# Optimization experiments

Measured on AMD Instinct MI355X. Metric: run time of the kernel, lower is better.

Reference implementation:

```python
import math
import jax, jax.numpy as jnp
from jax import lax
import numpy as np

D_MODEL = 1024
BATCH = 16
SEQ = 256
DEPTH = 2
DEC_BATCH = 4
DEC_SEQ = 1024
PAST_LEN = 512

GRID_W = 64
MIX_W = D_MODEL // 2
N_RET_HEADS = 4
RET_DK = MIX_W // N_RET_HEADS
RET_DV = MIX_W // N_RET_HEADS
RET_CHUNK = 128
SSM_CH = MIX_W
SSM_GROUP = 16
SSM_GROUPS = SSM_CH // SSM_GROUP
SSM_STATE = 64
NA_HEADS = 8
NA_HEAD_DIM = MIX_W // NA_HEADS
NA_KR = 8
NA_KW = 16
N_BRANCH = 3
D_FF = ((8 * D_MODEL // 3 + 127) // 128) * 128
ROPE_BASE = 10000.0
LN_EPS = 1e-5
NEG_INF = -1e30
DEEPNORM_ALPHA = (2 * DEPTH) ** 0.25
DEEPNORM_BETA = (8 * DEPTH) ** -0.25
IN_SPLITS = (MIX_W, MIX_W, MIX_W, MIX_W, SSM_CH, MIX_W, MIX_W, MIX_W, N_BRANCH * D_MODEL)
IN_COLS = sum(IN_SPLITS)


def _layer_norm(x, g, b):
    xf = x.astype(jnp.float32)
    mu = jnp.mean(xf, -1, keepdims=True)
    var = jnp.mean(jnp.square(xf - mu), -1, keepdims=True)
    return ((xf - mu) * lax.rsqrt(var + LN_EPS) * g.astype(jnp.float32) + b.astype(jnp.float32)).astype(x.dtype)


def _head_norm(o):
    mu = jnp.mean(o, -1, keepdims=True)
    var = jnp.mean(jnp.square(o - mu), -1, keepdims=True)
    return (o - mu) * lax.rsqrt(var + LN_EPS)


def _ada(cond, w_ada, b_ada):
    p = jax.nn.silu(cond) @ w_ada + b_ada
    return jnp.split(p[:, None, :], 6, axis=-1)


def _split_in(h, w_in):
    z = h @ w_in
    cuts = [int(o) for o in np.cumsum(IN_SPLITS)[:-1]]
    return jnp.split(z, cuts, axis=-1)


def _axial_rope(x):
    B, L, H, Dh = x.shape
    pos = jnp.arange(L)
    row = (pos // GRID_W).astype(jnp.float32)
    col = (pos % GRID_W).astype(jnp.float32)
    half = Dh // 2
    quarter = half // 2
    inv_freq = ROPE_BASE ** (-jnp.arange(quarter, dtype=jnp.float32) / quarter)

    def rot(xa, p):
        ang = p[:, None] * inv_freq[None, :]
        cos = jnp.cos(ang)[None, :, None, :]
        sin = jnp.sin(ang)[None, :, None, :]
        x1, x2 = xa[..., :quarter], xa[..., quarter:]
        return jnp.concatenate([x1 * cos - x2 * sin, x1 * sin + x2 * cos], -1)

    xf = x.astype(jnp.float32)
    return jnp.concatenate([rot(xf[..., :half], row), rot(xf[..., half:], col)], -1)


def _retention_scan(q, k, v, s0, log_gamma):
    B, L, H, DK = q.shape
    DV = v.shape[-1]
    C = RET_CHUNK
    n = L // C
    idx = jnp.arange(C, dtype=jnp.float32)
    diff = idx[:, None] - idx[None, :]
    inner_decay = jnp.where(diff >= 0, jnp.exp(log_gamma[:, None, None] * jnp.maximum(diff, 0.0)), 0.0)
    q_decay = jnp.exp(log_gamma[:, None] * (idx + 1.0)).T[None, :, :, None]
    k_decay = jnp.exp(log_gamma[:, None] * (C - 1.0 - idx)).T[None, :, :, None]
    chunk_decay = jnp.exp(log_gamma * C)[None, :, None, None]
    qc = q.reshape(B, n, C, H, DK).swapaxes(0, 1)
    kc = k.reshape(B, n, C, H, DK).swapaxes(0, 1)
    vc = v.reshape(B, n, C, H, DV).swapaxes(0, 1)

    def step(s, inp):
        qi, ki, vi = inp
        att = jnp.einsum('bqhd,bkhd->bhqk', qi, ki) * inner_decay[None]
        o = jnp.einsum('bhqk,bkhe->bqhe', att, vi)
        o = o + jnp.einsum('bqhd,bhde->bqhe', qi, s) * q_decay
        s = s * chunk_decay + jnp.einsum('bkhd,bkhe->bhde', ki * k_decay, vi)
        return s, o

    s, o = lax.scan(step, s0, (qc, kc, vc))
    return o.swapaxes(0, 1).reshape(B, L, H, DV), s


def _retention(q, k, v, g, s0, decay_logit):
    B, L = q.shape[:2]
    log_gamma = jax.nn.log_sigmoid(decay_logit.astype(jnp.float32))
    k = k * RET_DK ** -0.5
    s0 = s0.astype(jnp.float32)
    o_f, s_f = _retention_scan(q, k, v, s0[:, 0], log_gamma[0])
    o_b, s_b = _retention_scan(q[:, ::-1], k[:, ::-1], v[:, ::-1], s0[:, 1], log_gamma[1])
    o = _head_norm(o_f + o_b[:, ::-1]).reshape(B, L, MIX_W)
    out = o * jax.nn.silu(g.astype(jnp.float32))
    return out.astype(g.dtype), jnp.stack([s_f, s_b], axis=1)


def _complex_scan(bu, a_bar, h0):
    bu = bu.at[:, 0].add(a_bar * h0)
    a = jnp.broadcast_to(a_bar, bu.shape)

    def combine(e1, e2):
        a1, b1 = e1
        a2, b2 = e2
        return a1 * a2, a2 * b1 + b2

    _, xs = lax.associative_scan(combine, (a, bu), axis=1)
    return xs


def _s5(u, h0, a_re, a_im, log_dt, b_re, b_im, c_re, c_im, d_skip, w_glu):
    f32 = jnp.float32
    B, L, _ = u.shape
    uf = u.astype(f32)
    ug = uf.reshape(B, L, SSM_GROUPS, SSM_GROUP).astype(jnp.complex64)
    lam = lax.complex(jnp.minimum(a_re.astype(f32), -1e-4), a_im.astype(f32))
    dt = jnp.exp(log_dt.astype(f32))[..., None]
    a_bar = jnp.exp(lam * dt)
    b = lax.complex(b_re.astype(f32), b_im.astype(f32))
    b_bar = ((a_bar - 1.0) / lam)[..., None] * b[None]
    c = lax.complex(c_re.astype(f32), c_im.astype(f32))
    h0c = lax.complex(h0[..., 0].astype(f32), h0[..., 1].astype(f32))
    y = d_skip.astype(f32) * uf
    finals = []
    for di in range(2):
        ud = ug if di == 0 else ug[:, ::-1]
        bu = jnp.einsum('blgc,gpc->blgp', ud, b_bar[di])
        xs = _complex_scan(bu, a_bar[di], h0c[:, di])
        yd = jnp.einsum('blgp,gcp->blgc', xs, c[di]).real
        if di == 1:
            yd = yd[:, ::-1]
        y = y + yd.reshape(B, L, SSM_CH)
        finals.append(xs[:, -1])
    y = jax.nn.gelu(y)
    y = y * jax.nn.sigmoid(y @ w_glu.astype(f32))
    fin = jnp.stack(finals, axis=1)
    return y.astype(u.dtype), jnp.stack([fin.real, fin.imag], axis=-1)


def _context_attention(q, k, v):
    s = jnp.einsum('bqhd,bkhd->bhqk', q, k).astype(jnp.float32) * NA_HEAD_DIM ** -0.5
    p = jax.nn.softmax(s, axis=-1).astype(v.dtype)
    return jnp.einsum('bhqk,bkhd->bqhd', p, v)


def _neighbourhood_attention(q, k, v, k_ctx, v_ctx, rpb):
    B, L, H, Dh = q.shape
    rows = L // GRID_W
    kr = min(NA_KR, rows)
    ncb = GRID_W // NA_KW
    span = 2 * NA_KW
    r = jnp.arange(rows)
    key_rows = jnp.clip(r - kr // 2, 0, rows - kr)[:, None] + jnp.arange(kr)[None, :]
    qcol = jnp.arange(GRID_W).reshape(ncb, NA_KW)
    win_start = jnp.clip(qcol - NA_KW // 2, 0, GRID_W - NA_KW)
    blk_start = jnp.clip(jnp.arange(ncb) * NA_KW - NA_KW // 2, 0, GRID_W - span)
    key_cols = blk_start[:, None] + jnp.arange(span)[None, :]
    ridx = key_rows[:, None, :, None]
    cidx = key_cols[None, :, None, :]
    kb = k.reshape(B, rows, GRID_W, H, Dh)[:, ridx, cidx]
    vb = v.reshape(B, rows, GRID_W, H, Dh)[:, ridx, cidx]
    qb = q.reshape(B, rows, ncb, NA_KW, H, Dh)
    scale = Dh ** -0.5
    s_loc = jnp.einsum('brjqhd,brjkshd->bhrjqks', qb, kb).astype(jnp.float32) * scale
    kc = key_cols[:, None, :]
    valid = (kc >= win_start[:, :, None]) & (kc < win_start[:, :, None] + NA_KW)
    roff = key_rows - r[:, None] + NA_KR - 1
    coff = jnp.clip(kc - qcol[:, :, None] + NA_KW - 1, 0, 2 * NA_KW - 2)
    bias = rpb.astype(jnp.float32)[:, roff[:, None, None, :, None], coff[None, :, :, None, :]]
    s_loc = jnp.where(valid[None, None, None, :, :, None, :], s_loc + bias[None], NEG_INF)
    n_loc = kr * span
    s_loc = s_loc.reshape(B, H, rows, ncb, NA_KW, n_loc)
    s_ctx = jnp.einsum('brjqhd,bchd->bhrjqc', qb, k_ctx).astype(jnp.float32) * scale
    p = jax.nn.softmax(jnp.concatenate([s_loc, s_ctx], axis=-1), axis=-1).astype(v.dtype)
    p_loc = p[..., :n_loc].reshape(B, H, rows, ncb, NA_KW, kr, span)
    out = (jnp.einsum('bhrjqks,brjkshd->brjqhd', p_loc, vb)
           + jnp.einsum('bhrjqc,bchd->brjqhd', p[..., n_loc:], v_ctx))
    return out.reshape(B, L, H * Dh)


def _merge_branches(r_out, s_out, n_out, gates, w_branch, w_o):
    g = jax.nn.sigmoid(gates.astype(jnp.float32)).astype(r_out.dtype)
    ga, gb, gc = jnp.split(g, 3, axis=-1)
    merged = ga * (r_out @ w_branch[0]) + gb * (s_out @ w_branch[1]) + gc * (n_out @ w_branch[2])
    return merged @ w_o


def _conv_ffn(h, w_up, conv_w, conv_b, w_down):
    z = h @ w_up
    zp = jnp.pad(z, ((0, 0), (1, 1), (0, 0)))
    z = zp[:, :-2] * conv_w[0] + zp[:, 1:-1] * conv_w[1] + zp[:, 2:] * conv_w[2] + conv_b
    a, b = jnp.split(z, 2, axis=-1)
    return (jax.nn.gelu(a) * b) @ w_down


def _s5_call(su, h0, lw):
    return _s5(su, h0, lw['ssm_a_re'], lw['ssm_a_im'], lw['ssm_log_dt'], lw['ssm_b_re'], lw['ssm_b_im'],
               lw['ssm_c_re'], lw['ssm_c_im'], lw['ssm_d'], lw['ssm_w_glu'])


def _context_mixer(h, lw):
    B, L, _ = h.shape
    f32 = jnp.float32
    rq, rk, rv, rg, su, nq, nk, nv, gates = _split_in(h, lw['w_in'])
    rq = rq.reshape(B, L, N_RET_HEADS, RET_DK).astype(f32)
    rk = rk.reshape(B, L, N_RET_HEADS, RET_DK).astype(f32)
    rv = rv.reshape(B, L, N_RET_HEADS, RET_DV).astype(f32)
    zero_ret = jnp.zeros((B, 2, N_RET_HEADS, RET_DK, RET_DV), f32)
    r_out, ret_state = _retention(rq, rk, rv, rg, zero_ret, lw['ret_decay'])
    zero_ssm = jnp.zeros((B, 2, SSM_GROUPS, SSM_STATE, 2), f32)
    s_out, ssm_state = _s5_call(su, zero_ssm, lw)
    nq = nq.reshape(B, L, NA_HEADS, NA_HEAD_DIM)
# ... rest of the reference not shown
```

## Files before the change

kernel.hip:

```cpp
#include <hip/hip_runtime.h>
#include <hip/hip_cooperative_groups.h>
#include <cstdio>
namespace cg = cooperative_groups;

#ifndef SINGLE_LAUNCH
#define SINGLE_LAUNCH 1
#endif

typedef __attribute__((ext_vector_type(8))) short s8v;
typedef __attribute__((ext_vector_type(4))) float f4v;
typedef __attribute__((ext_vector_type(16))) float f16v;
typedef unsigned short u16;
typedef __attribute__((ext_vector_type(4))) unsigned u4v;
__device__ __forceinline__ s8v bc8(u4v x) { return __builtin_bit_cast(s8v, x); }


#define TALL 8192
#define TCTX 4096
#define ALPHA 1.41421356237309515f
#define LNEPS 1e-5f
#define VTR_LAT 2097152
#define NVT_LAT 2097152
#define OUT_SRET 8388608
#define OUT_SSSM 12582912
#define OUT_CK 12845056
#define OUT_CV 17039360
#define WT_IN 0
#define WT_GLU (WT_IN + 7168 * 1024)
#define WT_BR (WT_GLU + 512 * 512)
#define WT_O (WT_BR + 3 * 1024 * 512)
#define WT_UP (WT_O + 1024 * 1024)
#define WT_DOWN (WT_UP + 5632 * 1024)
#define WT_LAYER ((size_t)(WT_DOWN + 1024 * 2816))

struct Params {
  const float *x_prompt, *x_sample, *state_ret, *state_ssm, *cache_k, *cache_v, *c, *c_ctx;
  const float *w_ada, *b_ada, *w_in, *ret_decay, *a_re, *a_im, *log_dt, *b_re, *b_im, *c_re, *c_im;
  const float *ssm_d, *w_glu, *rpb, *w_branch, *w_o, *ln1_g, *ln1_b, *w_up, *conv_w, *conv_b, *w_down, *ln2_g, *ln2_b;
  float* out;
  char* ws;
};

typedef __bf16 bf2v __attribute__((ext_vector_type(2)));
typedef float fl2v __attribute__((ext_vector_type(2)));
__device__ __forceinline__ unsigned pack2(float a, float b) {
  fl2v f = {a, b};
  bf2v h = __builtin_convertvector(f, bf2v);
  return __builtin_bit_cast(unsigned, h);
}
__device__ __forceinline__ u16 f2bf(float f) { return (u16)(pack2(f, 0.f) & 0xffffu); }

constexpr size_t al256(size_t x) { return (x + 255) & ~(size_t)255; }
constexpr size_t EB = (size_t)TALL * 512 * 2;
constexpr size_t OFF_mod = 0;
constexpr size_t OFF_stats = OFF_mod + al256(2 * 5 * 6144 * 4);
constexpr size_t OFF_bar = OFF_stats + al256(2 * 2 * TALL * 2 * 4);
constexpr size_t ZERO_BYTES = OFF_bar + al256(3456 * 4);
constexpr size_t OFF_ropetab = ZERO_BYTES;
constexpr size_t OFF_abar = OFF_ropetab + al256(64 * 32 * 2 * 4);
constexpr size_t OFF_bbarT = OFF_abar + al256(2 * 2 * 32 * 64 * 2 * 4);
constexpr size_t OFF_cmT = OFF_bbarT + al256(2 * 2 * 32 * 128 * 16 * 2);
constexpr size_t OFF_CK = OFF_cmT + al256(2 * 2 * 32 * 16 * 128 * 2);
constexpr size_t OFF_CVt = OFF_CK + al256((size_t)2 * 4 * 512 * 512 * 2);
constexpr size_t OFF_S0t = OFF_CVt + al256((size_t)2 * 4 * 512 * 512 * 2);
constexpr size_t OFF_Wt = OFF_S0t + al256((size_t)2 * 4 * 2 * 4 * 128 * 128 * 2);
constexpr size_t OFF_REGION = OFF_Wt + al256(2 * WT_LAYER * 2);
constexpr size_t OFF_z2 = OFF_REGION;
constexpr size_t OFF_act = OFF_z2 + (size_t)TALL * 5632 * 2;
constexpr size_t OFF_pre1 = OFF_act + (size_t)TALL * 2816 * 2;
constexpr size_t WS_TOTAL = OFF_pre1 + (size_t)TALL * 1024 * 4;
constexpr size_t OFF_K = OFF_pre1;
constexpr size_t OFF_VtR = OFF_K + EB;
constexpr size_t OFF_NQ = OFF_VtR + EB;
constexpr size_t OFF_NK = OFF_NQ + EB;
constexpr size_t OFF_GT = OFF_REGION;
constexpr size_t OFF_rout = OFF_GT + (size_t)TALL * 3072 * 2;
constexpr size_t OFF_nout = OFF_rout + EB;
constexpr size_t OFF_YD = OFF_nout + EB;
constexpr size_t OFF_merged = OFF_YD;
constexpr size_t OFF_Q = OFF_YD + 2 * EB;
constexpr size_t OFF_sout = OFF_Q;
constexpr size_t OFF_KtR = OFF_Q + EB;
constexpr size_t OFF_G = OFF_KtR + EB / 2;
constexpr size_t OFF_SU = OFF_G + EB;
constexpr size_t OFF_NVt = OFF_SU + EB;
constexpr size_t OFF_h1 = OFF_NVt + EB;
constexpr size_t OFF_h2 = OFF_act;
static_assert(OFF_h1 + 2 * EB <= OFF_pre1, "mixer buffers overflow the z2+act area");
#define WS_h1 ((u16*)(p.ws + OFF_h1))
#define WS_h2 ((u16*)(p.ws + OFF_h2))
#define WS_mod ((float*)(p.ws + OFF_mod))
#define WS_stats ((float*)(p.ws + OFF_stats))
#define WS_ropetab ((float*)(p.ws + OFF_ropetab))
#define WS_abar ((float*)(p.ws + OFF_abar))
#define WS_pre1 ((float*)(p.ws + OFF_pre1))
#define WS_bbarT ((u16*)(p.ws + OFF_bbarT))
#define WS_cmT ((u16*)(p.ws + OFF_cmT))
#define WS_CK ((u16*)(p.ws + OFF_CK))
#define WS_CVt ((u16*)(p.ws + OFF_CVt))
#define WS_S0t ((u16*)(p.ws + OFF_S0t))
#define WS_Wt ((u16*)(p.ws + OFF_Wt))
#define WS_Q ((u16*)(p.ws + OFF_Q))
#define WS_K ((u16*)(p.ws + OFF_K))
#define WS_VtR ((u16*)(p.ws + OFF_VtR))
#define WS_KtR ((u16*)(p.ws + OFF_KtR))
#define WS_G ((u16*)(p.ws + OFF_G))
#define WS_SU ((u16*)(p.ws + OFF_SU))
#define WS_NQ ((u16*)(p.ws + OFF_NQ))
#define WS_NK ((u16*)(p.ws + OFF_NK))
#define WS_NVt ((u16*)(p.ws + OFF_NVt))
#define WS_GT ((u16*)(p.ws + OFF_GT))
#define WS_rout ((u16*)(p.ws + OFF_rout))
#define WS_sout ((u16*)(p.ws + OFF_sout))
#define WS_nout ((u16*)(p.ws + OFF_nout))
#define WS_YD ((u16*)(p.ws + OFF_YD))
#define WS_merged ((u16*)(p.ws + OFF_merged))
#define WS_z2 ((u16*)(p.ws + OFF_z2))
#define WS_act ((u16*)(p.ws + OFF_act))

__device__ __forceinline__ float bf2f(unsigned h) { return __uint_as_float((h & 0xffffu) << 16); }
__device__ __forceinline__ float bflo(unsigned w) { return __uint_as_float(w << 16); }
__device__ __forceinline__ float bfhi(unsigned w) { return __uint_as_float(w & 0xffff0000u); }
__device__ __forceinline__ float sigmoidf_(float x) { return 1.f / (1.f + __expf(-x)); }
__device__ __forceinline__ float siluf_(float x) { return x / (1.f + __expf(-x)); }
__device__ __forceinline__ float geluf_(float x) {
  float u = 0.7978845608028654f * (x + 0.044715f * x * x * x);
  float e = __expf(2.f * u);
  float t = 1.f - 2.f / (e + 1.f);
  return 0.5f * x * (1.f + t);
}
__device__ __forceinline__ f16v zero16() {
  return (f16v){0.f, 0.f, 0.f, 0.f, 0.f, 0.f, 0.f, 0.f, 0.f, 0.f, 0.f, 0.f, 0.f, 0.f, 0.f, 0.f};
}
__device__ __forceinline__ int ltid() { int t = threadIdx.x; asm volatile("" : "+v"(t)); return t; }
__device__ __forceinline__ int cond_of_row(int row) { return row < TCTX ? 0 : 1 + ((row - TCTX) >> 10); }

struct AArgs {
  const u16* A16; int lda;
  const float* A32lo; const float* A32hi;
  const float* stats;
  const float* lng; const float* lnb;
  const float* sc; const float* sh;
  const u16* SU; const u16* YD0; const u16* YD1; const float* dsk;
};

#define GST 72
#define LDS_GEMM (2 * 2 * 128 * GST * 2)
#define LDS_BYTES LDS_GEMM

template <int AMODE>
__device__ __forceinline__ void gemm_mainloop(char* smem, const AArgs& a, const u16* __restrict__ Bt, int ldb, int K,
                                              int m0, int n0, f16v (&acc)[2][2]) {
  u16* As = (u16*)smem;
  u16* Bs = As + 2 * 128 * GST;
  const int tid = ltid(), lane = tid & 63, wave = tid >> 6;
  const int wm = wave >> 1, wn = wave & 1;
  const int crow = tid >> 3, cch = tid & 7;
  const int frow = tid >> 4, fch = tid & 15;
  float rs[8], nm[8];
  const float* srow0 = nullptr;
  const float *gsc = nullptr, *gsh = nullptr;
  __syncthreads();
  if constexpr (AMODE == 1) {
    const int ci = cond_of_row(m0);
    gsc = a.sc + ci * 6144; gsh = a.sh + ci * 6144;
#pragma unroll
    for (int i = 0; i < 8; ++i) {
      rs[i] = 1.f; nm[i] = 0.f;
      if (a.stats) {
        const int row = m0 + frow + 16 * i;
        const float s = a.stats[row * 2], q = a.stats[row * 2 + 1];
        const float mu = s * (1.f / 1024.f);
        const float var = q * (1.f / 1024.f) - mu * mu;
        rs[i] = rsqrtf(fmaxf(var, 0.f) + LNEPS);
        nm[i] = -mu * rs[i];
      }
    }
    const int row0 = m0 + frow;
    srow0 = (row0 < TCTX ? a.A32lo + (size_t)row0 * 1024 : a.A32hi + (size_t)(row0 - TCTX) * 1024) + fch * 4;
  }
  acc[0][0] = zero16(); acc[0][1] = zero16(); acc[1][0] = zero16(); acc[1][1] = zero16();

  u4v ra[12], rb[4];
  float4 q0, q1, q2, q3;
  q0 = q1 = q3 = make_float4(0.f, 0.f, 0.f, 0.f); q2 = make_float4(1.f, 1.f, 1.f, 1.f);
  const u16* brow = Bt + (size_t)(n0 + crow) * ldb + cch * 8;
  auto issue = [&](int kt) {
    if constexpr (AMODE == 1) {
      const int k = kt * 64 + fch * 4;
      q0 = *(const float4*)(gsc + k); q1 = *(const float4*)(gsh + k);
      if (a.lng) { q2 = *(const float4*)(a.lng + k); q3 = *(const float4*)(a.lnb + k); }
    } else if constexpr (AMODE == 2) {
      const int k0 = kt * 64 + cch * 8;
      q0 = *(const float4*)(a.dsk + k0); q1 = *(const float4*)(a.dsk + k0 + 4);
    }
    if constexpr (AMODE == 0) {
      const u16* ap = a.A16 + (size_t)(m0 + crow) * a.lda + kt * 64 + cch * 8;
#pragma unroll
      for (int i = 0; i < 4; ++i) ra[i] = *(const u4v*)(ap + (size_t)(32 * i) * a.lda);
    } else if constexpr (AMODE == 1) {
#pragma unroll
      for (int i = 0; i < 8; ++i) ra[i] = *(const u4v*)(srow0 + (size_t)(16 * i) * 1024 + kt * 64);
    } else {
      const size_t o = (size_t)(m0 + crow) * 512 + kt * 64 + cch * 8;
#pragma unroll
      for (int i = 0; i < 4; ++i) {
        ra[i] = *(const u4v*)(a.SU + o + (size_t)(32 * i) * 512);
        ra[4 + i] = *(const u4v*)(a.YD0 + o + (size_t)(32 * i) * 512);
        ra[8 + i] = *(const u4v*)(a.YD1 + o + (size_t)(32 * i) * 512);
      }
// ... 736 lines not shown
  }
  u4v cfrag[4];
#pragma unroll
  for (int ks = 0; ks < 4; ++ks) cfrag[ks] = *(const u4v*)(WS_cmT + ((size_t)tg * 16 + l15) * 128 + ks * 32 + g4 * 8);
  float xr = 0.f, xi = 0.f;
  if (latent) {
    const float* h0 = p.state_ssm + ((size_t)(((b * 2 + l) * 2 + dir) * 32 + g) * 64 + lane) * 2;
    xr = h0[0]; xi = h0[1];
  }
  u16* yd = WS_YD + (size_t)dir * TALL * 512;
  __syncthreads();
  const int nsub = L >> 4;
  u4v afn = (u4v){0u, 0u, 0u, 0u};
  if (g4 < 2) {
    const int pos = dir == 0 ? l15 : L - 1 - l15;
    afn = *(const u4v*)(WS_SU + (size_t)(tokbase + pos) * 512 + g * 16 + g4 * 8);
  }
#pragma unroll 1
  for (int sub = 0; sub < nsub; ++sub) {
    const u4v af = afn;
    if (g4 < 2 && sub + 1 < nsub) {
      const int tau = (sub + 1) * 16 + l15;
      const int pos = dir == 0 ? tau : L - 1 - tau;
      afn = *(const u4v*)(WS_SU + (size_t)(tokbase + pos) * 512 + g * 16 + g4 * 8);
    }
#pragma unroll
    for (int nt = 0; nt < 8; ++nt) {
      f4v c = (f4v){0.f, 0.f, 0.f, 0.f};
      c = __builtin_amdgcn_mfma_f32_16x16x32_bf16(bc8(af), bc8(bfrag[nt]), c, 0, 0, 0);
#pragma unroll
      for (int r = 0; r < 4; ++r) buf[(g4 * 4 + r) * 132 + nt * 16 + l15] = c[r];
    }
    __builtin_amdgcn_wave_barrier();
#pragma unroll
    for (int i = 0; i < 16; ++i) {
      const float bur = buf[i * 132 + lane], bui = buf[i * 132 + 64 + lane];
      const float nr = ar * xr - ai * xi + bur;
      const float ni = ar * xi + ai * xr + bui;
      xr = nr; xi = ni;
      buf[i * 132 + lane] = xr;
      buf[i * 132 + 64 + lane] = xi;
    }
    __builtin_amdgcn_wave_barrier();
    f4v y = (f4v){0.f, 0.f, 0.f, 0.f};
#pragma unroll
    for (int ks = 0; ks < 4; ++ks) {
      const float* bp = buf + l15 * 132 + ks * 32 + g4 * 8;
      float4 v0 = *(const float4*)(bp), v1 = *(const float4*)(bp + 4);
      const u4v xa = (u4v){pack2(v0.x, v0.y), pack2(v0.z, v0.w), pack2(v1.x, v1.y), pack2(v1.z, v1.w)};
      y = __builtin_amdgcn_mfma_f32_16x16x32_bf16(bc8(xa), bc8(cfrag[ks]), y, 0, 0, 0);
    }
#pragma unroll
    for (int r = 0; r < 4; ++r) {
      const int tau = sub * 16 + g4 * 4 + r;
      const int pos = dir == 0 ? tau : L - 1 - tau;
      yd[(size_t)(tokbase + pos) * 512 + g * 16 + l15] = f2bf(y[r]);
    }
    __builtin_amdgcn_wave_barrier();
  }
  if (!latent) {
    float* o = p.out + OUT_SSSM + ((size_t)(((b * 2 + l) * 2 + dir) * 32 + g) * 64 + lane) * 2;
    o[0] = xr; o[1] = xi;
  }
}

#define MX_S5 320
#define MX_RET 512
#define MX_NA 512
#define MX_CA 512
#define MX_RS 128
#define MX_ITEMS (MX_S5 + MX_RET + MX_NA + MX_CA + MX_RS)
__device__ __forceinline__ void mixer_item(const Params& p, char* smem, int l, int item) {
  if (item < 64) { s5_item(p, smem, l, item); return; }
  item -= 64;
  if (item < 256) { attn_item<128, 0>(p, smem, l, item); return; }
  item -= 256;
  if (item < 512) { attn_item<64, 2>(p, smem, l, item); return; }
  item -= 512;
  if (item < 256) { s5_item(p, smem, l, 64 + item); return; }
  item -= 256;
  if (item < 256) { attn_item<128, 0>(p, smem, l, 256 + item); return; }
  item -= 256;
  if (item < 512) { attn_item<64, 1>(p, smem, l, item); return; }
  item -= 512;
  retstate_item(p, l, item);
}

__device__ __forceinline__ void p3a_item(const Params& p, char* smem, int l, int item) {
  const int mt = item & 63, nt = item >> 6;
  const int m0 = mt * 128, n0 = nt * 128;
  const int tid = ltid(), lane = tid & 63, wave = tid >> 6, wm = wave >> 1, wn = wave & 1;
  AArgs a{};
  a.SU = WS_SU; a.YD0 = WS_YD; a.YD1 = WS_YD + (size_t)TALL * 512; a.dsk = p.ssm_d + l * 512;
  f16v acc[2][2];
  gemm_mainloop<2>(smem, a, WS_Wt + WT_LAYER * l + WT_GLU, 512, 512, m0, n0, acc);
#pragma unroll
  for (int mi = 0; mi < 2; ++mi)
#pragma unroll
    for (int reg = 0; reg < 16; ++reg) {
      const int row = EPI_ROW(mi, reg);
#pragma unroll
      for (int ni = 0; ni < 2; ++ni) {
        const int col = EPI_COL(ni);
        const size_t off = (size_t)row * 512 + col;
        float y = geluf_(a.dsk[col] * bf2f(WS_SU[off]) + bf2f(a.YD0[off]) + bf2f(a.YD1[off]));
        WS_sout[off] = f2bf(y * sigmoidf_(acc[mi][ni][reg]));
      }
    }
}

__device__ __forceinline__ void p3b_item(const Params& p, char* smem, int l, int item) {
  const int mt = item & 63, nt = item >> 6;
  const int m0 = mt * 128, n0 = nt * 128;
  const int tid = ltid(), lane = tid & 63, wave = tid >> 6, wm = wave >> 1, wn = wave & 1;
  int nbr = 3;
  asm volatile("" : "+s"(nbr));
#pragma unroll 1
  for (int br = 0; br < nbr; ++br) {
    const u16* Abr = br == 0 ? WS_rout : (br == 1 ? WS_sout : WS_nout);
    f16v acc[2][2];
    gemm_mainloop0(smem, Abr, 512, WS_Wt + WT_LAYER * l + WT_BR + (size_t)br * 512 * 1024, 512, 512, m0, n0, acc);
    u16* Cs = (u16*)smem;
    {
      const int rl0 = wm * 64 + 4 * (lane >> 5), cl0 = wn * 64 + (lane & 31);
#pragma unroll
      for (int mi = 0; mi < 2; ++mi)
#pragma unroll
        for (int reg = 0; reg < 16; ++reg) {
          const int rl = rl0 + mi * 32 + (reg & 3) + 8 * (reg >> 2);
          Cs[rl * CST + cl0] = f2bf(acc[mi][0][reg]);
          Cs[rl * CST + cl0 + 32] = f2bf(acc[mi][1][reg]);
        }
    }
    __syncthreads();
    int tl = tid;
    asm volatile("" : "+v"(tl));
#pragma unroll
    for (int i = 0; i < 8; ++i) {
      const int c = tl + 256 * i, r = c >> 4, ch = c & 15;
      const u4v av = *(const u4v*)(Cs + r * CST + ch * 8);
      const u4v gv = *(const u4v*)(WS_GT + (size_t)(m0 + r) * 3072 + br * 1024 + n0 + ch * 8);
      u16* mp = WS_merged + (size_t)(m0 + r) * 1024 + n0 + ch * 8;
      u4v mv = (u4v){0u, 0u, 0u, 0u};
      if (br > 0) mv = *(const u4v*)mp;
      u4v ov;
#pragma unroll
      for (int j = 0; j < 4; ++j)
        ov[j] = pack2(fmaf(bflo(gv[j]), bflo(av[j]), bflo(mv[j])), fmaf(bfhi(gv[j]), bfhi(av[j]), bfhi(mv[j])));
      *(u4v*)mp = ov;
    }
  }
}

__device__ __forceinline__ void p3c_item(const Params& p, char* smem, int l, int item, bool do_stats = true) {
  const int mt = item & 63, nt = item >> 6;
  const int m0 = mt * 128, n0 = nt * 128;
  const int tid = ltid(), lane = tid & 63, wave = tid >> 6, wm = wave >> 1, wn = wave & 1;
  f16v acc[2][2];
  gemm_mainloop0(smem, WS_merged, 1024, WS_Wt + WT_LAYER * l + WT_O, 1024, 1024, m0, n0, acc);
  const int ci = cond_of_row(m0);
  const float* g1 = WS_mod + (l * 5 + ci) * 6144 + 2048;
  float* st1 = WS_stats + (size_t)(l * 2 + 0) * TALL * 2;
  const float* st2p = WS_stats + (size_t)(0 * 2 + 1) * TALL * 2;
  const int c0 = EPI_COL(0), c1 = EPI_COL(1);
  const float g1a = g1[c0], g1b = g1[c1];
  float lga = 1.f, lgb = 1.f, lba = 0.f, lbb = 0.f;
  if (l == 1) { lga = p.ln2_g[c0]; lgb = p.ln2_g[c1]; lba = p.ln2_b[c0]; lbb = p.ln2_b[c1]; }
#pragma unroll
  for (int mi = 0; mi < 2; ++mi)
#pragma unroll
    for (int reg = 0; reg < 16; ++reg) {
      const int row = EPI_ROW(mi, reg);
      float xa, xb;
      if (l == 0) {
        const float* xr = row < TCTX ? p.x_prompt + (size_t)row * 1024 : p.x_sample + (size_t)(row - TCTX) * 1024;
        xa = xr[c0]; xb = xr[c1];
      } else {
        const float s = st2p[row * 2], q = st2p[row * 2 + 1];
        const float mu = s * (1.f / 1024.f);
        const float rstd = rsqrtf(fmaxf(q * (1.f / 1024.f) - mu * mu, 0.f) + LNEPS);
        xa = (p.out[(size_t)row * 1024 + c0] - mu) * rstd * lga + lba;
        xb = (p.out[(size_t)row * 1024 + c1] - mu) * rstd * lgb + lbb;
      }
      const float va = ALPHA * xa + g1a * acc[mi][0][reg];
      const float vb = ALPHA * xb + g1b * acc[mi][1][reg];
      WS_pre1[(size_t)row * 1024 + c0] = va;
      WS_pre1[(size_t)row * 1024 + c1] = vb;
      if (do_stats) stats_accum(st1, row, va, vb, lane);
    }
}

__device__ __forceinline__ void p4_item(const Params& p, char* smem, int l, int item) {
  const int mt = item & 63, nt = item >> 6;
  const int m0 = mt * 128, n0 = nt * 128;
  const int tid = ltid(), lane = tid & 63, wave = tid >> 6, wm = wave >> 1, wn = wave & 1;
  f16v acc[2][2];
  gemm_mainloop0(smem, WS_h2, 1024, WS_Wt + WT_LAYER * l + WT_UP, 1024, 1024, m0, n0, acc);
  u16* Cs = (u16*)smem;
  const int rl0 = wm * 64 + 4 * (lane >> 5), cl0 = wn * 64 + (lane & 31);
#pragma unroll
  for (int mi = 0; mi < 2; ++mi)
#pragma unroll
    for (int reg = 0; reg < 16; ++reg) {
      const int rl = rl0 + mi * 32 + (reg & 3) + 8 * (reg >> 2);
      Cs[rl * CST + cl0] = f2bf(acc[mi][0][reg]);
      Cs[rl * CST + cl0 + 32] = f2bf(acc[mi][1][reg]);
    }
  __syncthreads();
  cs_store(Cs, WS_z2 + (size_t)m0 * 5632 + n0, 5632, tid);
}

__device__ __forceinline__ void p4b_item(const Params& p, int l, int item) {
  const int tid = ltid();
  if (tid >= 176) return;
  const int rb = item >> 1, hf = item & 1;
  const int j0 = (hf * 176 + tid) * 8;
  const float* cw = p.conv_w + (size_t)l * 3 * 5632;
  const float* cb = p.conv_b + (size_t)l * 5632;
  float wa[3][8], wb[3][8], ba[8], bb[8];
#pragma unroll
  for (int t = 0; t < 3; ++t)
#pragma unroll
    for (int h = 0; h < 2; ++h) {
      const float4 x = *(const float4*)(cw + t * 5632 + j0 + 4 * h), y = *(const float4*)(cw + t * 5632 + 2816 + j0 + 4 * h);
      wa[t][4 * h] = x.x; wa[t][4 * h + 1] = x.y; wa[t][4 * h + 2] = x.z; wa[t][4 * h + 3] = x.w;
      wb[t][4 * h] = y.x; wb[t][4 * h + 1] = y.y; wb[t][4 * h + 2] = y.z; wb[t][4 * h + 3] = y.w;
    }
#pragma unroll
  for (int h = 0; h < 2; ++h) {
    const float4 x = *(const float4*)(cb + j0 + 4 * h), y = *(const float4*)(cb + 2816 + j0 + 4 * h);
    ba[4 * h] = x.x; ba[4 * h + 1] = x.y; ba[4 * h + 2] = x.z; ba[4 * h + 3] = x.w;
    bb[4 * h] = y.x; bb[4 * h + 1] = y.y; bb[4 * h + 2] = y.z; bb[4 * h + 3] = y.w;
  }
  const int row0 = rb * 32;
  int pos0, L;
  if (row0 < TCTX) { pos0 = row0 & 255; L = 256; } else { pos0 = (row0 - TCTX) & 1023; L = 1024; }
  const u16* zr = WS_z2 + (size_t)row0 * 5632 + j0;
  const u4v zero = (u4v){0u, 0u, 0u, 0u};
  u4v pa = zero, pb = zero;
  if (pos0 > 0) { pa = *(const u4v*)(zr - 5632); pb = *(const u4v*)(zr - 5632 + 2816); }
  u4v ca = *(const u4v*)(zr), cb2 = *(const u4v*)(zr + 2816);
#pragma unroll 2
  for (int r = 0; r < 32; ++r) {
    u4v na = zero, nb = zero;
    if (pos0 + r < L - 1) { na = *(const u4v*)(zr + (size_t)(r + 1) * 5632); nb = *(const u4v*)(zr + (size_t)(r + 1) * 5632 + 2816); }
    u4v ov;
#pragma unroll
    for (int w = 0; w < 4; ++w) {
      const float a0 = wa[0][2 * w] * bflo(pa[w]) + wa[1][2 * w] * bflo(ca[w]) + wa[2][2 * w] * bflo(na[w]) + ba[2 * w];
      const float a1 = wa[0][2 * w + 1] * bfhi(pa[w]) + wa[1][2 * w + 1] * bfhi(ca[w]) + wa[2][2 * w + 1] * bfhi(na[w]) + ba[2 * w + 1];
      const float b0 = wb[0][2 * w] * bflo(pb[w]) + wb[1][2 * w] * bflo(cb2[w]) + wb[2][2 * w] * bflo(nb[w]) + bb[2 * w];
      const float b1 = wb[0][2 * w + 1] * bfhi(pb[w]) + wb[1][2 * w + 1] * bfhi(cb2[w]) + wb[2][2 * w + 1] * bfhi(nb[w]) + bb[2 * w + 1];
      ov[w] = pack2(geluf_(a0) * b0, geluf_(a1) * b1);
    }
    *(u4v*)(WS_act + (size_t)(row0 + r) * 2816 + j0) = ov;
    pa = ca; pb = cb2; ca = na; cb2 = nb;
  }
}

__device__ __forceinline__ void p5_item(const Params& p, char* smem, int l, int item, bool do_stats = true) {
  const int mt = item & 63, nt = item >> 6;
  const int m0 = mt * 128, n0 = nt * 128;
  const int tid = ltid(), lane = tid & 63, wave = tid >> 6, wm = wave >> 1, wn = wave & 1;
  f16v acc[2][2];
  gemm_mainloop0(smem, WS_act, 2816, WS_Wt + WT_LAYER * l + WT_DOWN, 2816, 2816, m0, n0, acc);
  const int ci = cond_of_row(m0);
  const float* g2 = WS_mod + (l * 5 + ci) * 6144 + 5 * 1024;
  const float* st1 = WS_stats + (size_t)(l * 2 + 0) * TALL * 2;
  float* st2 = WS_stats + (size_t)(l * 2 + 1) * TALL * 2;
  const int c0 = EPI_COL(0), c1 = EPI_COL(1);
  const float g2a = g2[c0], g2b = g2[c1];
  const float lga = p.ln1_g[l * 1024 + c0], lgb = p.ln1_g[l * 1024 + c1];
  const float lba = p.ln1_b[l * 1024 + c0], lbb = p.ln1_b[l * 1024 + c1];
#pragma unroll
  for (int mi = 0; mi < 2; ++mi)
#pragma unroll
    for (int reg = 0; reg < 16; ++reg) {
      const int row = EPI_ROW(mi, reg);
      const float s = st1[row * 2], q = st1[row * 2 + 1];
      const float mu = s * (1.f / 1024.f);
      const float rstd = rsqrtf(fmaxf(q * (1.f / 1024.f) - mu * mu, 0.f) + LNEPS);
      const float xa = (WS_pre1[(size_t)row * 1024 + c0] - mu) * rstd * lga + lba;
      const float xb = (WS_pre1[(size_t)row * 1024 + c1] - mu) * rstd * lgb + lbb;
      const float va = ALPHA * xa + g2a * acc[mi][0][reg];
      const float vb = ALPHA * xb + g2b * acc[mi][1][reg];
      p.out[(size_t)row * 1024 + c0] = va;
      p.out[(size_t)row * 1024 + c1] = vb;
      if (do_stats) stats_accum(st2, row, va, vb, lane);
    }
}

__device__ __forceinline__ void final_item(const Params& p, int item) {
  const float* st = WS_stats + (size_t)(1 * 2 + 1) * TALL * 2;
  const int c = ltid() * 4;
  const float4 g = *(const float4*)(p.ln2_g + 1024 + c);
  const float4 b = *(const float4*)(p.ln2_b + 1024 + c);
  for (int r = 0; r < 8; ++r) {
    const int row = item * 8 + r;
    const float s = st[row * 2], q = st[row * 2 + 1];
    const float mu = s * (1.f / 1024.f);
    const float rstd = rsqrtf(fmaxf(q * (1.f / 1024.f) - mu * mu, 0.f) + LNEPS);
    float4 v = *(float4*)(p.out + (size_t)row * 1024 + c);
    v.x = (v.x - mu) * rstd * g.x + b.x;
    v.y = (v.y - mu) * rstd * g.y + b.y;
    v.z = (v.z - mu) * rstd * g.z + b.z;
    v.w = (v.w - mu) * rstd * g.w + b.w;
    *(float4*)(p.out + (size_t)row * 1024 + c) = v;
  }
}

#define XB_TMO      128
#define XB_XCNT(j)  (256  + 64 * (j))
#define XB_XSUB(j)  (1280 + 64 * (j))
#define XB_XGEN(j)  (2304 + 64 * (j))
#define XB_TOP      3328
#define XB_TOPGEN   3392
#define XCD_BAR_WORDS 3456
#define XB_SPIN_CAP (1u << 18)
#define LAS __attribute__((address_space(3)))

__device__ __forceinline__ unsigned xb_ld(unsigned* p)              { return __hip_atomic_load(p, __ATOMIC_RELAXED, __HIP_MEMORY_SCOPE_AGENT); }
__device__ __forceinline__ unsigned xb_add(unsigned* p, unsigned v) { return __hip_atomic_fetch_add(p, v, __ATOMIC_RELAXED, __HIP_MEMORY_SCOPE_AGENT); }
__device__ __forceinline__ unsigned xb_xcc_id() { return (unsigned)__builtin_amdgcn_s_getreg((3 << 11) | 20) & 0xFu; }
#define XB_SPIN(cond, bar) do { unsigned _sp = 0; while (cond) { __builtin_amdgcn_s_sleep(1); \
    if ((++_sp & 255u) == 0u) { if (xb_ld(&(bar)[XB_TMO])) break; if (_sp > XB_SPIN_CAP) { atomicAdd(&(bar)[XB_TMO], 1u); break; } } } } while (0)

struct XcdBarrier {
    unsigned* bar; unsigned x;
    volatile LAS unsigned* st;
};

__device__ __forceinline__ XcdBarrier xcd_barrier_post(unsigned* bar, volatile LAS unsigned* st) {
    XcdBarrier b; b.bar = bar; b.x = xb_xcc_id(); b.st = st;
    if (threadIdx.x == 0) (void)xb_add(&bar[XB_XCNT(b.x)], 1u);
    return b;
}
__device__ __forceinline__ void xcd_barrier_complete(unsigned* bar, unsigned x, unsigned& nloc, unsigned& nx) {
    const unsigned G = gridDim.x * gridDim.y * gridDim.z;
    unsigned sum, cnt, mine, sp = 0u;
    for (;;) {
        sum = 0u; cnt = 0u; mine = 0u;
#pragma unroll
        for (unsigned j = 0; j < 16; ++j) { const unsigned c = xb_ld(&bar[XB_XCNT(j)]); sum += c; cnt += (c > 0u) ? 1u : 0u; mine = (j == x) ? c : mine; }
        if (sum == G) break;
        __builtin_amdgcn_s_sleep(1);
        if ((++sp & 255u) == 0u) { if (xb_ld(&bar[XB_TMO])) break; if (sp > XB_SPIN_CAP) { atomicAdd(&bar[XB_TMO], 1u); break; } }
    }
    nloc = mine > 0u ? mine : 1u; nx = cnt > 0u ? cnt : 1u;
}

__device__ __forceinline__ void xcd_barrier(const XcdBarrier& b) {
    asm volatile("s_waitcnt vmcnt(0)" ::: "memory");
    __syncthreads();
    if (threadIdx.x == 0) {
        unsigned* bar = b.bar;
        __builtin_amdgcn_s_waitcnt(0);
        unsigned nloc = b.st[0], nx = b.st[1];
        if (nloc == 0u) { xcd_barrier_complete(bar, b.x, nloc, nx); b.st[0] = nloc; b.st[1] = nx; }
        const unsigned old = xb_add(&bar[XB_XSUB(b.x)], 1u);
        const unsigned gen = old / nloc;
        if (old + 1u == (gen + 1u) * nloc) {
            __builtin_amdgcn_fence(__ATOMIC_RELEASE, "agent");
            asm volatile("s_waitcnt vmcnt(0)" ::: "memory");
            const unsigned og = xb_add(&bar[XB_TOP], 1u);
            const unsigned tg = og / nx;
            if (og + 1u == (tg + 1u) * nx) xb_add(&bar[XB_TOPGEN], 1u);
            else XB_SPIN(xb_ld(&bar[XB_TOPGEN]) == tg, bar);
            __builtin_amdgcn_fence(__ATOMIC_ACQUIRE, "agent");
            xb_add(&bar[XB_XGEN(b.x)], 1u);
            asm volatile("s_waitcnt vmcnt(0)" ::: "memory");
        } else {
            XB_SPIN(xb_ld(&bar[XB_XGEN(b.x)]) == gen, bar);
            __builtin_amdgcn_fence(__ATOMIC_ACQUIRE, "agent");
            asm volatile("s_waitcnt vmcnt(0)" ::: "memory");
        }
    }
    __syncthreads();
}


#define NPHASES 22
#ifndef REPMASK
#define REPMASK 0
#endif
#define REPS(PH) (((PH) == 0 ? (REPMASK >> 10) : (PH) == 21 ? (REPMASK >> 11) : (REPMASK >> (((PH) - 1) % 10))) & 1)
#define RUN_PHASE(PH, N, CALL)                                              \
  if (ph_lo <= (PH) && (PH) < ph_hi) {                                      \
    for (int rep_ = 0; rep_ <= REPS(PH); ++rep_)                            \
    for (int it = blockIdx.x; it < (N); it += nb) { CALL; }                 \
    if ((PH) + 1 < ph_hi) xcd_barrier(xb);                                  \
  }
#define RUN_GEMM_PHASE(PH, NT, CALL)                                                          \
  if (ph_lo <= (PH) && (PH) < ph_hi) {                                                        \
    const int xcd_ = blockIdx.x & 7, slot_ = blockIdx.x >> 3, spx_ = (int)gridDim.x >> 3;      \
    const int nsuper_ = 8 * (((NT) + 7) >> 3);                                                \
    for (int rep_ = 0; rep_ <= REPS(PH); ++rep_)                                              \
    for (int s_ = xcd_; s_ < nsuper_; s_ += 8)                                                \
      for (int j_ = slot_; j_ < 64; j_ += spx_) {                                             \
        const int mt_ = (s_ & 7) * 8 + (j_ & 7), nt_ = (s_ >> 3) * 8 + (j_ >> 3);             \
        if (nt_ < (NT)) { const int it = nt_ * 64 + mt_; CALL; }                              \
      }                                                                                       \
    if ((PH) + 1 < ph_hi) xcd_barrier(xb);                                                    \
  }
#define RUN_LAYER(L)                                                         \
  RUN_PHASE(1 + 10 * (L) + 0, 1024, hmat_item(p, (L), 0, it))                \
  RUN_GEMM_PHASE(1 + 10 * (L) + 1, 56, p1_item(p, smem, (L), it))            \
  RUN_PHASE(1 + 10 * (L) + 2, MX_ITEMS, mixer_item(p, smem, (L), it))        \
  RUN_GEMM_PHASE(1 + 10 * (L) + 3, 4, p3a_item(p, smem, (L), it))            \
  RUN_GEMM_PHASE(1 + 10 * (L) + 4, 8, p3b_item(p, smem, (L), it))            \
  RUN_GEMM_PHASE(1 + 10 * (L) + 5, 8, p3c_item(p, smem, (L), it, rep_ == 0)) \
  RUN_PHASE(1 + 10 * (L) + 6, 1024, hmat_item(p, (L), 1, it))                \
  RUN_GEMM_PHASE(1 + 10 * (L) + 7, 44, p4_item(p, smem, (L), it))            \
  RUN_PHASE(1 + 10 * (L) + 8, 512, p4b_item(p, (L), it))                     \
  RUN_GEMM_PHASE(1 + 10 * (L) + 9, 8, p5_item(p, smem, (L), it, rep_ == 0))

__global__ void __launch_bounds__(256, 2) mega(Params p, int ph_lo, int ph_hi) {
  extern __shared__ __attribute__((aligned(16))) char smem[];
  __shared__ uint4 xb_words;
  const int nb = gridDim.x;
  if (threadIdx.x == 0) xb_words = make_uint4(0u, 0u, 0u, 0u);
  __syncthreads();
  XcdBarrier xb;
  xb.bar = (unsigned*)(p.ws + OFF_bar); xb.x = 0; xb.st = (volatile LAS unsigned*)&xb_words;
  if (ph_hi - ph_lo > 1) xb = xcd_barrier_post((unsigned*)(p.ws + OFF_bar), (volatile LAS unsigned*)&xb_words);
  if (ph_hi > 1000) cg::this_grid().sync();
  RUN_PHASE(0, P0_ITEMS, phase0_item(p, smem, it))
  RUN_LAYER(0)
  RUN_LAYER(1)
  RUN_PHASE(21, 1024, final_item(p, it))
}

extern "C" void kernel_launch(void* const* d_in, const int* in_sizes, int n_in, void* d_out, int out_size, void* d_ws,
                              size_t ws_size, hipStream_t stream) {
  Params p{};
  const float** ins = (const float**)&p;
  for (int i = 0; i < 32; ++i) ins[i] = (const float*)d_in[i];
  p.out = (float*)d_out;
  char* ws = (char*)d_ws;
  p.ws = ws;
  if (WS_TOTAL > ws_size) {
    fprintf(stderr, "kernel_launch: workspace too small (%zu needed, %zu given)\n", (size_t)WS_TOTAL, ws_size);
    return;
  }
  (void)hipMemsetAsync(ws, 0, ZERO_BYTES, stream);
#if SINGLE_LAUNCH
  static int grid_blocks = 0;
  if (!grid_blocks) {
    int dev = 0, cus = 0, per_cu = 0;
    (void)hipGetDevice(&dev);
    (void)hipDeviceGetAttribute(&cus, hipDeviceAttributeMultiprocessorCount, dev);
    (void)hipFuncSetAttribute((const void*)mega, hipFuncAttributeMaxDynamicSharedMemorySize, LDS_BYTES);
    (void)hipOccupancyMaxActiveBlocksPerMultiprocessor(&per_cu, mega, 256, LDS_BYTES);
    if (per_cu > 2) per_cu = 2;
    if (per_cu < 1) per_cu = 1;
    grid_blocks = cus * per_cu;
  }
  int lo = 0, hi = NPHASES;
  void* args[] = {&p, &lo, &hi};
  hipError_t e = hipLaunchCooperativeKernel((void*)mega, dim3(grid_blocks), dim3(256), args, LDS_BYTES, stream);
  if (e != hipSuccess) fprintf(stderr, "cooperative launch failed: %s (grid %d)\n", hipGetErrorString(e), grid_blocks);
#else
  for (int ph = 0; ph < NPHASES; ++ph) {
    hipLaunchKernelGGL(mega, dim3(512), dim3(256), LDS_BYTES, stream, p, ph, ph + 1);
  }
#endif
}
```

Before: 1.754 ms.

## Use atomic work queue for mixer phase and stage residual epilogues through LDS

Replaces the static strided assignment of mixer items with a dynamic work queue driven by a global atomic counter, so blocks pull items as they finish, which balances uneven mixer item costs. The residual epilogues of the output projection and FFN down GEMMs are also rewritten to stage the gated accumulator through shared memory as fp32. Rows are then processed with coalesced float4 loads and stores and shuffle-reduced LayerNorm statistics with one atomic per row. The queue adds per-item block syncs and relies on the counters being zeroed. The LDS staging adds an extra sync and shared-memory traffic.

Measured after the change: 1.701 ms. -3.0%, faster.

```diff
diff --git a/kernel.hip b/kernel.hip
--- a/kernel.hip
+++ b/kernel.hip
@@ -55,7 +55,8 @@
 constexpr size_t OFF_mod = 0;
 constexpr size_t OFF_stats = OFF_mod + al256(2 * 5 * 6144 * 4);
 constexpr size_t OFF_bar = OFF_stats + al256(2 * 2 * TALL * 2 * 4);
-constexpr size_t ZERO_BYTES = OFF_bar + al256(3456 * 4);
+constexpr size_t OFF_ctr = OFF_bar + al256(3456 * 4);
+constexpr size_t ZERO_BYTES = OFF_ctr + al256(8 * 256);
 constexpr size_t OFF_ropetab = ZERO_BYTES;
 constexpr size_t OFF_abar = OFF_ropetab + al256(64 * 32 * 2 * 4);
 constexpr size_t OFF_bbarT = OFF_abar + al256(2 * 2 * 32 * 64 * 2 * 4);
@@ -1098,6 +1099,58 @@
   }
 }
 
+
+#define CFS 132
+__device__ __forceinline__ void epi_resid(char* smem, f16v (&acc)[2][2], int m0, int n0, const float* __restrict__ gvec,
+                                          const float* __restrict__ xlo, const float* __restrict__ xhi,
+                                          const float* __restrict__ xstats, const float* __restrict__ lng,
+                                          const float* __restrict__ lnb, float* __restrict__ dst,
+                                          float* __restrict__ stats_out, bool do_stats) {
+  float* Cf = (float*)smem;
+  const int tid = ltid(), lane = tid & 63, wave = tid >> 6, wm = wave >> 1, wn = wave & 1;
+  {
+    const int rl0 = wm * 64 + 4 * (lane >> 5), cl0 = wn * 64 + (lane & 31);
+    const float ga = gvec[n0 + cl0], gb = gvec[n0 + cl0 + 32];
+#pragma unroll
+    for (int mi = 0; mi < 2; ++mi)
+#pragma unroll
+      for (int reg = 0; reg < 16; ++reg) {
+        const int rl = rl0 + mi * 32 + (reg & 3) + 8 * (reg >> 2);
+        Cf[rl * CFS + cl0] = ga * acc[mi][0][reg];
+        Cf[rl * CFS + cl0 + 32] = gb * acc[mi][1][reg];
+      }
+  }
+  __syncthreads();
+  const int ch = tid & 31, r0 = tid >> 5;
+  const int col = n0 + ch * 4;
+  float4 g4 = make_float4(1.f, 1.f, 1.f, 1.f), b4 = make_float4(0.f, 0.f, 0.f, 0.f);
+  if (xstats) { g4 = *(const float4*)(lng + col); b4 = *(const float4*)(lnb + col); }
+  const float* xbase = (m0 < TCTX ? xlo + (size_t)m0 * 1024 : xhi + (size_t)(m0 - TCTX) * 1024) + col;
+#pragma unroll 4
+  for (int i = 0; i < 16; ++i) {
+    const int r = r0 + 8 * i;
+    const int row = m0 + r;
+    const float4 v = *(const float4*)(Cf + r * CFS + ch * 4);
+    float4 x = *(const float4*)(xbase + (size_t)r * 1024);
+    if (xstats) {
+      const float s = xstats[row * 2], q = xstats[row * 2 + 1];
+      const float mu = s * (1.f / 1024.f);
+      const float rstd = rsqrtf(fmaxf(q * (1.f / 1024.f) - mu * mu, 0.f) + LNEPS);
+      x.x = (x.x - mu) * rstd * g4.x + b4.x; x.y = (x.y - mu) * rstd * g4.y + b4.y;
+      x.z = (x.z - mu) * rstd * g4.z + b4.z; x.w = (x.w - mu) * rstd * g4.w + b4.w;
+    }
+    float4 o;
+    o.x = ALPHA * x.x + v.x; o.y = ALPHA * x.y + v.y; o.z = ALPHA * x.z + v.z; o.w = ALPHA * x.w + v.w;
+    *(float4*)(dst + (size_t)row * 1024 + col) = o;
+    if (do_stats) {
+      float ss = o.x + o.y + o.z + o.w, qq = o.x * o.x + o.y * o.y + o.z * o.z + o.w * o.w;
+#pragma unroll
+      for (int sh = 1; sh < 32; sh <<= 1) { ss += __shfl_xor(ss, sh); qq += __shfl_xor(qq, sh); }
+      if (ch == 0) { atomicAdd(stats_out + row * 2, ss); atomicAdd(stats_out + row * 2 + 1, qq); }
+    }
+  }
+}
+
 __device__ __forceinline__ void p3c_item(const Params& p, char* smem, int l, int item, bool do_stats = true) {
   const int mt = item & 63, nt = item >> 6;
   const int m0 = mt * 128, n0 = nt * 128;
@@ -1107,33 +1160,11 @@
   const int ci = cond_of_row(m0);
   const float* g1 = WS_mod + (l * 5 + ci) * 6144 + 2048;
   float* st1 = WS_stats + (size_t)(l * 2 + 0) * TALL * 2;
-  const float* st2p = WS_stats + (size_t)(0 * 2 + 1) * TALL * 2;
-  const int c0 = EPI_COL(0), c1 = EPI_COL(1);
-  const float g1a = g1[c0], g1b = g1[c1];
-  float lga = 1.f, lgb = 1.f, lba = 0.f, lbb = 0.f;
-  if (l == 1) { lga = p.ln2_g[c0]; lgb = p.ln2_g[c1]; lba = p.ln2_b[c0]; lbb = p.ln2_b[c1]; }
-#pragma unroll
-  for (int mi = 0; mi < 2; ++mi)
-#pragma unroll
-    for (int reg = 0; reg < 16; ++reg) {
-      const int row = EPI_ROW(mi, reg);
-      float xa, xb;
-      if (l == 0) {
-        const float* xr = row < TCTX ? p.x_prompt + (size_t)row * 1024 : p.x_sample + (size_t)(row - TCTX) * 1024;
-        xa = xr[c0]; xb = xr[c1];
-      } else {
-        const float s = st2p[row * 2], q = st2p[row * 2 + 1];
-        const float mu = s * (1.f / 1024.f);
-        const float rstd = rsqrtf(fmaxf(q * (1.f / 1024.f) - mu * mu, 0.f) + LNEPS);
-        xa = (p.out[(size_t)row * 1024 + c0] - mu) * rstd * lga + lba;
-        xb = (p.out[(size_t)row * 1024 + c1] - mu) * rstd * lgb + lbb;
-      }
-      const float va = ALPHA * xa + g1a * acc[mi][0][reg];
-      const float vb = ALPHA * xb + g1b * acc[mi][1][reg];
-      WS_pre1[(size_t)row * 1024 + c0] = va;
-      WS_pre1[(size_t)row * 1024 + c1] = vb;
-      if (do_stats) stats_accum(st1, row, va, vb, lane);
-    }
+  if (l == 0)
+    epi_resid(smem, acc, m0, n0, g1, p.x_prompt, p.x_sample, nullptr, nullptr, nullptr, WS_pre1, st1, do_stats);
+  else
+    epi_resid(smem, acc, m0, n0, g1, p.out, p.out + (size_t)TCTX * 1024, WS_stats + (size_t)(0 * 2 + 1) * TALL * 2, p.ln2_g, p.ln2_b,
+              WS_pre1, st1, do_stats);
 }
 
 __device__ __forceinline__ void p4_item(const Params& p, char* smem, int l, int item) {
@@ -1212,28 +1243,8 @@
   gemm_mainloop0(smem, WS_act, 2816, WS_Wt + WT_LAYER * l + WT_DOWN, 2816, 2816, m0, n0, acc);
   const int ci = cond_of_row(m0);
   const float* g2 = WS_mod + (l * 5 + ci) * 6144 + 5 * 1024;
-  const float* st1 = WS_stats + (size_t)(l * 2 + 0) * TALL * 2;
-  float* st2 = WS_stats + (size_t)(l * 2 + 1) * TALL * 2;
-  const int c0 = EPI_COL(0), c1 = EPI_COL(1);
-  const float g2a = g2[c0], g2b = g2[c1];
-  const float lga = p.ln1_g[l * 1024 + c0], lgb = p.ln1_g[l * 1024 + c1];
-  const float lba = p.ln1_b[l * 1024 + c0], lbb = p.ln1_b[l * 1024 + c1];
-#pragma unroll
-  for (int mi = 0; mi < 2; ++mi)
-#pragma unroll
-    for (int reg = 0; reg < 16; ++reg) {
-      const int row = EPI_ROW(mi, reg);
-      const float s = st1[row * 2], q = st1[row * 2 + 1];
-      const float mu = s * (1.f / 1024.f);
-      const float rstd = rsqrtf(fmaxf(q * (1.f / 1024.f) - mu * mu, 0.f) + LNEPS);
-      const float xa = (WS_pre1[(size_t)row * 1024 + c0] - mu) * rstd * lga + lba;
-      const float xb = (WS_pre1[(size_t)row * 1024 + c1] - mu) * rstd * lgb + lbb;
-      const float va = ALPHA * xa + g2a * acc[mi][0][reg];
-      const float vb = ALPHA * xb + g2b * acc[mi][1][reg];
-      p.out[(size_t)row * 1024 + c0] = va;
-      p.out[(size_t)row * 1024 + c1] = vb;
-      if (do_stats) stats_accum(st2, row, va, vb, lane);
-    }
+  epi_resid(smem, acc, m0, n0, g2, WS_pre1, WS_pre1 + (size_t)TCTX * 1024, WS_stats + (size_t)(l * 2 + 0) * TALL * 2,
+            p.ln1_g + l * 1024, p.ln1_b + l * 1024, p.out, WS_stats + (size_t)(l * 2 + 1) * TALL * 2, do_stats);
 }
 
 __device__ __forceinline__ void final_item(const Params& p, int item) {
@@ -1348,10 +1359,25 @@
       }                                                                                       \
     if ((PH) + 1 < ph_hi) xcd_barrier(xb);                                                    \
   }
+#define RUN_MIXER_PHASE(PH, L)                                                                \
+  if (ph_lo <= (PH) && (PH) < ph_hi) {                                                        \
+    for (int rep_ = 0; rep_ <= REPS(PH); ++rep_) {                                            \
+      unsigned* ctr_ = (unsigned*)(p.ws + OFF_ctr) + 64 * (2 * (L) + rep_);                   \
+      for (;;) {                                                                              \
+        __syncthreads();                                                                      \
+        if (threadIdx.x == 0) wq_item = (int)atomicAdd(ctr_, 1u);                             \
+        __syncthreads();                                                                      \
+        const int it = wq_item;                                                               \
+        if (it >= MX_ITEMS) break;                                                            \
+        mixer_item(p, smem, (L), it);                                                         \
+      }                                                                                       \
+    }                                                                                         \
+    if ((PH) + 1 < ph_hi) xcd_barrier(xb);                                                    \
+  }
 #define RUN_LAYER(L)                                                         \
   RUN_PHASE(1 + 10 * (L) + 0, 1024, hmat_item(p, (L), 0, it))                \
   RUN_GEMM_PHASE(1 + 10 * (L) + 1, 56, p1_item(p, smem, (L), it))            \
-  RUN_PHASE(1 + 10 * (L) + 2, MX_ITEMS, mixer_item(p, smem, (L), it))        \
+  RUN_MIXER_PHASE(1 + 10 * (L) + 2, (L))                                     \
   RUN_GEMM_PHASE(1 + 10 * (L) + 3, 4, p3a_item(p, smem, (L), it))            \
   RUN_GEMM_PHASE(1 + 10 * (L) + 4, 8, p3b_item(p, smem, (L), it))            \
   RUN_GEMM_PHASE(1 + 10 * (L) + 5, 8, p3c_item(p, smem, (L), it, rep_ == 0)) \
@@ -1363,6 +1389,7 @@
 __global__ void __launch_bounds__(256, 2) mega(Params p, int ph_lo, int ph_hi) {
   extern __shared__ __attribute__((aligned(16))) char smem[];
   __shared__ uint4 xb_words;
+  __shared__ int wq_item;
   const int nb = gridDim.x;
   if (threadIdx.x == 0) xb_words = make_uint4(0u, 0u, 0u, 0u);
   __syncthreads();
```
